# Optimization experiments

Measured on AMD Instinct MI355X. Metric: run time of the kernel, lower is better.

## Reference

```python
"""Hybrid streaming-encoder residual block (DEPTH layers, pre-RMSNorm, parallel gated branches).

Each layer: h = RMSNorm(x); one combined input projection of h feeds three parallel branches
  A: chunked softmax attention (8 heads x 128) over a 9-chunk key band (own chunk + 8 previous),
     per-head QK-RMSNorm, learned per-head bias indexed by clipped relative distance;
  B: RWKV-7 time mixing (16 heads x 64): token-shift lerp, data-dependent decay, in-context
     learning rate, vector-valued delta-rule state update, per-head GroupNorm and bonus term;
  C: cross-attention (4 heads x 256) into 256 RMS-normalised memory tokens, QK-RMSNorm.
Every branch output is multiplied by a SiLU gate path of its own width (from the combined
projection), projected to D_MODEL, merged with per-channel sigmoid gates computed from h
(one gate per branch), then one output projection and the residual add.

Inputs: x (BATCH, SEQ, D_MODEL), mem (BATCH, N_MEM, D_MODEL), per-layer weights stacked on a
leading DEPTH axis. Output: (BATCH, SEQ, D_MODEL).
"""
import numpy as np
import jax
import jax.numpy as jnp
from jax import lax

D_MODEL = 2048
BATCH = 8
SEQ = 2048
DEPTH = 1

CHUNK = 64
N_MEM = 256
NORM_EPS = 1e-6
NEG_INF = -1e30

A_HEADS = 8
A_HEAD_DIM = 128
A_WIDTH = A_HEADS * A_HEAD_DIM
A_LEFT_CHUNKS = 8
A_BAND = (A_LEFT_CHUNKS + 1) * CHUNK
REL_CLIP = 128

B_HEADS = 16
B_HEAD_DIM = 64
B_WIDTH = B_HEADS * B_HEAD_DIM
DECAY_LORA = 64
ICLR_LORA = 64
GN_EPS = 64e-5

C_HEADS = 4
C_HEAD_DIM = 256
C_WIDTH = C_HEADS * C_HEAD_DIM

IN_SPLITS = (A_WIDTH,) * 4 + (B_WIDTH,) * 4 + (DECAY_LORA, ICLR_LORA) + (C_WIDTH,) * 2 + (D_MODEL,) * 3
IN_COLS = sum(IN_SPLITS)


def rms_norm(x, g):
    xf = x.astype(jnp.float32)
    y = xf * lax.rsqrt(jnp.mean(xf * xf, axis=-1, keepdims=True) + NORM_EPS)
    return (y * g.astype(jnp.float32)).astype(x.dtype)


def _rel_index():
    r = np.arange(CHUNK)[:, None]
    m = np.arange(A_BAND)[None, :]
    dist = r + A_LEFT_CHUNKS * CHUNK - m
    return np.clip(dist, -REL_CLIP, REL_CLIP) + REL_CLIP


def chunked_band_attention(q, k, v, rel_bias):
    bsz, s, h, dh = q.shape
    n_chunks = s // CHUNK
    pad = A_LEFT_CHUNKS * CHUNK
    kp = jnp.pad(k, ((0, 0), (pad, 0), (0, 0), (0, 0)))
    vp = jnp.pad(v, ((0, 0), (pad, 0), (0, 0), (0, 0)))
    bias = rel_bias[:, _rel_index()].astype(jnp.float32)
    band_pos = jnp.arange(A_BAND) - pad
    scale = dh ** -0.5

    def one_chunk(c):
        start = c * CHUNK
        qc = lax.dynamic_slice_in_dim(q, start, CHUNK, axis=1)
        kc = lax.dynamic_slice_in_dim(kp, start, A_BAND, axis=1)
        vc = lax.dynamic_slice_in_dim(vp, start, A_BAND, axis=1)
        sc = jnp.einsum('bqhd,bkhd->bhqk', qc, kc, preferred_element_type=jnp.float32) * scale + bias
        valid = (start + band_pos) >= 0
        sc = jnp.where(valid[None, None, None, :], sc, NEG_INF)
        p = jax.nn.softmax(sc, axis=-1)
        return jnp.einsum('bhqk,bkhd->bqhd', p.astype(vc.dtype), vc)

    out = lax.map(one_chunk, jnp.arange(n_chunks))
    return jnp.transpose(out, (1, 0, 2, 3, 4)).reshape(bsz, s, h * dh)


def token_shift_lerp(p, mu):
    prev = jnp.pad(p, ((0, 0), (1, 0), (0, 0)))[:, :-1]
    return p + mu * (prev - p)


def rwkv7_scan(r, decay, k, v, a_vec, b_vec):
    bsz, _, h, n = r.shape

    def step(state, inp):
        r_t, w_t, k_t, v_t, a_t, b_t = inp
        sa = jnp.einsum('bhij,bhj->bhi', state, a_t)
        state = state * w_t[:, :, None, :] + sa[..., None] * b_t[:, :, None, :] + v_t[..., None] * k_t[:, :, None, :]
        return state, jnp.einsum('bhij,bhj->bhi', state, r_t)

    xs = tuple(jnp.moveaxis(t, 1, 0) for t in (r, decay, k, v, a_vec, b_vec))
    s0 = jnp.zeros((bsz, h, n, n), jnp.float32)
    _, out = lax.scan(step, s0, xs)
    return jnp.moveaxis(out, 0, 1)


def rwkv7_time_mix(p_r, p_k, p_v, p_wd, p_ad, mu_rkv, mu_w, mu_a, w0, w2, a0, a2, k_k, k_a, r_k, ln_w, ln_b):
    f = lambda t: t.astype(jnp.float32)
    p_r, p_k, p_v, p_wd, p_ad = f(p_r), f(p_k), f(p_v), f(p_wd), f(p_ad)
    bsz, s, _ = p_r.shape
    r = token_shift_lerp(p_r, f(mu_rkv[0]))
    k = token_shift_lerp(p_k, f(mu_rkv[1]))
    v = token_shift_lerp(p_v, f(mu_rkv[2]))
    wd = token_shift_lerp(p_wd, f(mu_w))
    ad = token_shift_lerp(p_ad, f(mu_a))
    w = -jax.nn.softplus(-(f(w0) + jnp.tanh(wd) @ f(w2))) - 0.5
    decay = jnp.exp(-jnp.exp(w))
    a = jax.nn.sigmoid(f(a0) + ad @ f(a2))
    heads = lambda t: t.reshape(bsz, s, B_HEADS, B_HEAD_DIM)
    kk = heads(k * f(k_k))
    kk = kk * lax.rsqrt(jnp.maximum(jnp.sum(kk * kk, axis=-1, keepdims=True), 1e-24))
    k = k * (1.0 + (a - 1.0) * f(k_a))
    rh, kh, vh, ah, dh = heads(r), heads(k), heads(v), heads(a), heads(decay)
    o = rwkv7_scan(rh, dh, kh, vh, -kk, kk * ah)
    mean = jnp.mean(o, axis=-1, keepdims=True)
    var = jnp.mean(jnp.square(o - mean), axis=-1, keepdims=True)
    o = ((o - mean) * lax.rsqrt(var + GN_EPS)).reshape(bsz, s, B_WIDTH) * f(ln_w) + f(ln_b)
    bonus = jnp.sum(rh * kh * f(r_k), axis=-1, keepdims=True) * vh
    return o + bonus.reshape(bsz, s, B_WIDTH)


def memory_cross_attention(q, mk, mv):
    bsz, s, h, dh = q.shape
    sc = jnp.einsum('bshd,bmhd->bhsm', q, mk, preferred_element_type=jnp.float32) * (dh ** -0.5)
    p = jax.nn.softmax(sc, axis=-1)
    out = jnp.einsum('bhsm,bmhd->bshd', p.astype(mv.dtype), mv)
    return out.reshape(bsz, s, h * dh)


def hybrid_layer(x, mem, norm_g, w_in, a_q_g, a_k_g, a_rel_bias, w_up_a,
                 b_mu_rkv, b_mu_w, b_mu_a, b_w0, b_w2, b_a0, b_a2, b_k_k, b_k_a, b_r_k,
                 b_ln_w, b_ln_b, w_up_b, mem_norm_g, w_mem_kv, c_q_g, c_k_g, w_up_c, w_o):
    bsz, s, _ = x.shape
    h = rms_norm(x, norm_g)
    proj = h @ w_in
    offsets = np.cumsum(np.array(IN_SPLITS))[:-1].tolist()
    (aq, ak, av, az, br, bk, bv, bz, bwd, bad, cq, cz, ga, gb, gc) = jnp.split(proj, offsets, axis=-1)

    aq = rms_norm(aq.reshape(bsz, s, A_HEADS, A_HEAD_DIM), a_q_g)
    ak = rms_norm(ak.reshape(bsz, s, A_HEADS, A_HEAD_DIM), a_k_g)
    av = av.reshape(bsz, s, A_HEADS, A_HEAD_DIM)
    ya = chunked_band_attention(aq, ak, av, a_rel_bias) * jax.nn.silu(az)

    yb = rwkv7_time_mix(br, bk, bv, bwd, bad, b_mu_rkv, b_mu_w, b_mu_a, b_w0, b_w2, b_a0, b_a2,
                        b_k_k, b_k_a, b_r_k, b_ln_w, b_ln_b).astype(x.dtype) * jax.nn.silu(bz)

    m = rms_norm(mem, mem_norm_g)
    mk, mv = jnp.split(m @ w_mem_kv, 2, axis=-1)
    mk = rms_norm(mk.reshape(bsz, N_MEM, C_HEADS, C_HEAD_DIM), c_k_g)
    mv = mv.reshape(bsz, N_MEM, C_HEADS, C_HEAD_DIM)
    cq = rms_norm(cq.reshape(bsz, s, C_HEADS, C_HEAD_DIM), c_q_g)
    yc = memory_cross_attention(cq, mk, mv) * jax.nn.silu(cz)

    merged = (jax.nn.sigmoid(ga) * (ya @ w_up_a)
              + jax.nn.sigmoid(gb) * (yb @ w_up_b)
              + jax.nn.sigmoid(gc) * (yc @ w_up_c))
    return x + merged @ w_o


def setup_inputs(seed: int = 0) -> dict:
    key = jax.random.key(seed)
    ks = jax.random.split(key, 32)
    nrm = lambda k, shape, sc: jax.random.normal(k, shape, jnp.float32) * sc
    L = DEPTH
    return {
        "x": nrm(ks[0], (BATCH, SEQ, D_MODEL), 1.0),
        "mem": nrm(ks[1], (BATCH, N_MEM, D_MODEL), 1.0),
        "norm_g": 1.0 + nrm(ks[2], (L, D_MODEL), 0.1),
        "w_in": nrm(ks[3], (L, D_MODEL, IN_COLS), D_MODEL ** -0.5),
        "a_q_g": 1.0 + nrm(ks[4], (L, A_HEAD_DIM), 0.1),
        "a_k_g": 1.0 + nrm(ks[5], (L, A_HEAD_DIM), 0.1),
        "a_rel_bias": nrm(ks[6], (L, A_HEADS, 2 * REL_CLIP + 1), 0.5),
        "w_up_a": nrm(ks[7], (L, A_WIDTH, D_MODEL), A_WIDTH ** -0.5),
        "b_mu_rkv": jax.random.uniform(ks[8], (L, 3, B_WIDTH), jnp.float32),
        "b_mu_w": jax.random.uniform(ks[9], (L, DECAY_LORA), jnp.float32),
        "b_mu_a": jax.random.uniform(ks[10], (L, ICLR_LORA), jnp.float32),
        "b_w0": jax.random.uniform(ks[11], (L, B_WIDTH), jnp.float32, minval=-3.0, maxval=0.5),
        "b_w2": nrm(ks[12], (L, DECAY_LORA, B_WIDTH), 0.1),
        "b_a0": nrm(ks[13], (L, B_WIDTH), 0.5),
        "b_a2": nrm(ks[14], (L, ICLR_LORA, B_WIDTH), 0.1),
        "b_k_k": 0.85 + nrm(ks[15], (L, B_WIDTH), 0.05),
        "b_k_a": 1.0 + nrm(ks[16], (L, B_WIDTH), 0.05),
        "b_r_k": nrm(ks[17], (L, B_HEADS, B_HEAD_DIM), 0.1),
        "b_ln_w": 1.0 + nrm(ks[18], (L, B_WIDTH), 0.1),
        "b_ln_b": nrm(ks[19], (L, B_WIDTH), 0.02),
        "w_up_b": nrm(ks[20], (L, B_WIDTH, D_MODEL), B_WIDTH ** -0.5),
        "mem_norm_g": 1.0 + nrm(ks[21], (L, D_MODEL), 0.1),
        "w_mem_kv": nrm(ks[22], (L, D_MODEL, 2 * C_WIDTH), D_MODEL ** -0.5),
        "c_q_g": 1.0 + nrm(ks[23], (L, C_HEAD_DIM), 0.1),
        "c_k_g": 1.0 + nrm(ks[24], (L, C_HEAD_DIM), 0.1),
        "w_up_c": nrm(ks[25], (L, C_WIDTH, D_MODEL), C_WIDTH ** -0.5),
        "w_o": nrm(ks[26], (L, D_MODEL, D_MODEL), D_MODEL ** -0.5),
    }


def reference(x, mem, norm_g, w_in, a_q_g, a_k_g, a_rel_bias, w_up_a,
              b_mu_rkv, b_mu_w, b_mu_a, b_w0, b_w2, b_a0, b_a2, b_k_k, b_k_a, b_r_k,
              b_ln_w, b_ln_b, w_up_b, mem_norm_g, w_mem_kv, c_q_g, c_k_g, w_up_c, w_o):
    for l in range(DEPTH):
        x = hybrid_layer(x, mem, norm_g[l], w_in[l], a_q_g[l], a_k_g[l], a_rel_bias[l], w_up_a[l],
                         b_mu_rkv[l], b_mu_w[l], b_mu_a[l], b_w0[l], b_w2[l], b_a0[l], b_a2[l],
                         b_k_k[l], b_k_a[l], b_r_k[l], b_ln_w[l], b_ln_b[l], w_up_b[l],
                         mem_norm_g[l], w_mem_kv[l], c_q_g[l], c_k_g[l], w_up_c[l], w_o[l])
    return x
```

## Files before the change

kernel.hip:

```cpp
#include <hip/hip_runtime.h>
#include <hip/hip_cooperative_groups.h>
#include <cstdio>
namespace cg = cooperative_groups;

#define DI __device__ __forceinline__
#define LAS __attribute__((address_space(3)))
typedef unsigned short bf16_t;
typedef short bf16x8 __attribute__((ext_vector_type(8)));
typedef float f32x2 __attribute__((ext_vector_type(2)));
typedef float f32x4 __attribute__((ext_vector_type(4)));
typedef float f32x16 __attribute__((ext_vector_type(16)));
typedef unsigned u32x2 __attribute__((ext_vector_type(2)));
typedef unsigned u32x4 __attribute__((ext_vector_type(4)));
typedef __bf16 bf16v2 __attribute__((ext_vector_type(2)));

constexpr int T_TOK = 16384, DM = 2048, SEQ = 2048, NB = 8, NMEM = 256;
constexpr int INC = 16512;
constexpr int NTHREADS = 512;
constexpr int LDS_BYTES = 139264;

constexpr size_t SZ_WT = (size_t)INC * DM * 2;
constexpr size_t OFF_WT = 0;
constexpr size_t OFF_WMEM = OFF_WT + SZ_WT;
constexpr size_t OFF_WUA = OFF_WMEM + (size_t)2048 * 2048 * 2;
constexpr size_t OFF_WUB = OFF_WUA + (size_t)2048 * 1024 * 2;
constexpr size_t OFF_WUC = OFF_WUB + (size_t)2048 * 1024 * 2;
constexpr size_t OFF_WO = OFF_WUC + (size_t)2048 * 1024 * 2;
constexpr size_t OFF_H = OFF_WO + (size_t)2048 * 2048 * 2;
constexpr size_t OFF_M = OFF_H + (size_t)T_TOK * 2048 * 2;
constexpr size_t OFF_PA = OFF_M + (size_t)2048 * 2048 * 2;
constexpr size_t OFF_PB = OFF_PA + (size_t)T_TOK * 3072 * 2;
constexpr size_t OFF_PL = OFF_PB + (size_t)T_TOK * 4096 * 2;
constexpr size_t OFF_PC = OFF_PL + (size_t)T_TOK * 256 * 2;
constexpr size_t OFF_VT = OFF_PC + (size_t)T_TOK * 2048 * 2;
constexpr size_t OFF_MK = OFF_VT + (size_t)1024 * T_TOK * 2;
constexpr size_t OFF_MVT = OFF_MK + (size_t)2048 * 1024 * 2;
constexpr size_t OFF_CTR = OFF_MVT + (size_t)1024 * 2048 * 2;
constexpr size_t WS_END = OFF_CTR + 256;
constexpr size_t OFF_MERGED = OFF_PB;
constexpr size_t OFF_SCR = OFF_PB + (size_t)T_TOK * 2048 * 2;
constexpr size_t OFF_G = OFF_PA;
constexpr size_t SCR_PER_WG = 2 * 131072;
constexpr size_t OFF_YA = 0, OFF_YB = (size_t)T_TOK * 1024 * 2, OFF_YC = 2 * OFF_YB;

struct Params {
    const float* in[27];
    float* out;
    unsigned char* ws;
    int G; int pad;
};
enum { I_X = 0, I_MEM, I_NORMG, I_WIN, I_AQG, I_AKG, I_RELB, I_WUPA, I_MURKV, I_MUW, I_MUA, I_W0, I_W2, I_A0, I_A2, I_KK, I_KA, I_RK, I_LNW, I_LNB, I_WUPB,
       I_MEMG, I_WMEMKV, I_CQG, I_CKG, I_WUPC, I_WO };

DI unsigned pack2(float lo, float hi) { f32x2 v = {lo, hi}; bf16v2 b = __builtin_convertvector(v, bf16v2); return __builtin_bit_cast(unsigned, b); }
DI float bflo(unsigned u) { return __uint_as_float(u << 16); }
DI float bfhi(unsigned u) { return __uint_as_float(u & 0xffff0000u); }
DI float sigmoidf_(float x) { return __builtin_amdgcn_rcpf(1.0f + __expf(-x)); }
DI float siluf_(float x) { return x * sigmoidf_(x); }
DI float wave_sum(float v) {
#pragma unroll
    for (int o = 32; o > 0; o >>= 1) v += __shfl_xor(v, o);
    return v;
}
template <int CTRL> DI float dpp_mov(float x) { return __int_as_float(__builtin_amdgcn_update_dpp(0, __float_as_int(x), CTRL, 0xf, 0xf, false)); }
DI float reduce8(float x) {
    x += dpp_mov<0xB1>(x);
    x += dpp_mov<0x4E>(x);
    x += dpp_mov<0x141>(x);
    return x;
}
DI int crow(int i, int h) { return (i & 3) + 8 * (i >> 2) + 4 * h; }
#define MFMA32(a, b, c) __builtin_amdgcn_mfma_f32_32x32x16_bf16((a), (b), (c), 0, 0, 0)

DI void transpose_tile(const float* __restrict__ src, bf16_t* __restrict__ dst, int R, int C, int tr, int tc, float* lds) {
    const int tid = threadIdx.x;
    const int r = tid >> 3, cs = (tid & 7) * 8;
    const float* sp = src + (size_t)(tr * 64 + r) * C + tc * 64 + cs;
    f32x4 v0 = *(const f32x4*)sp, v1 = *(const f32x4*)(sp + 4);
    float* lp = lds + r * 65 + cs;
    lp[0] = v0[0]; lp[1] = v0[1]; lp[2] = v0[2]; lp[3] = v0[3]; lp[4] = v1[0]; lp[5] = v1[1]; lp[6] = v1[2]; lp[7] = v1[3];
    __syncthreads();
    const int c = tid >> 3, ks = (tid & 7) * 8;
    u32x4 o;
    o[0] = pack2(lds[(ks + 0) * 65 + c], lds[(ks + 1) * 65 + c]);
    o[1] = pack2(lds[(ks + 2) * 65 + c], lds[(ks + 3) * 65 + c]);
    o[2] = pack2(lds[(ks + 4) * 65 + c], lds[(ks + 5) * 65 + c]);
    o[3] = pack2(lds[(ks + 6) * 65 + c], lds[(ks + 7) * 65 + c]);
    *(u32x4*)(dst + (size_t)(tc * 64 + c) * R + tr * 64 + ks) = o;
    __syncthreads();
}
DI void rmsnorm_row2048(const float* __restrict__ x, const float* __restrict__ g, bf16_t* __restrict__ out, int lane) {
    f32x4 v[8]; float ss = 0.f;
#pragma unroll
    for (int i = 0; i < 8; ++i) { v[i] = ((const f32x4*)x)[i * 64 + lane]; ss += v[i][0] * v[i][0] + v[i][1] * v[i][1] + v[i][2] * v[i][2] + v[i][3] * v[i][3]; }
    ss = wave_sum(ss);
    const float rstd = rsqrtf(ss * (1.0f / 2048.0f) + 1e-6f);
#pragma unroll
    for (int i = 0; i < 8; ++i) {
        const f32x4 g4 = ((const f32x4*)g)[i * 64 + lane];
        u32x2 o; o[0] = pack2(v[i][0] * rstd * g4[0], v[i][1] * rstd * g4[1]); o[1] = pack2(v[i][2] * rstd * g4[2], v[i][3] * rstd * g4[3]);
        ((u32x2*)out)[i * 64 + lane] = o;
    }
}
DI void phase0(const Params& p, unsigned char* smem) {
    float* lds = (float*)smem;
    const int G = p.G, c = blockIdx.x;
    if (c == 0 && threadIdx.x == 0) { *(unsigned*)(p.ws + OFF_CTR) = 0u; *(unsigned*)(p.ws + OFF_CTR + 64) = 0u; }
    constexpr int N_WIN = 32 * 258, N_SQ = 32 * 32, N_UP = 16 * 32;
    constexpr int NTR = N_WIN + N_SQ + 3 * N_UP + N_SQ;
    for (int u = c; u < NTR; u += G) {
        int l = u;
        if (l < N_WIN) { transpose_tile(p.in[I_WIN], (bf16_t*)(p.ws + OFF_WT), 2048, INC, l & 31, l >> 5, lds); continue; }
        l -= N_WIN;
        if (l < N_SQ) { transpose_tile(p.in[I_WMEMKV], (bf16_t*)(p.ws + OFF_WMEM), 2048, 2048, l & 31, l >> 5, lds); continue; }
        l -= N_SQ;
        if (l < 3 * N_UP) {
            const int w = l / N_UP; l -= w * N_UP;
            const float* src = w == 0 ? p.in[I_WUPA] : (w == 1 ? p.in[I_WUPB] : p.in[I_WUPC]);
            bf16_t* dst = (bf16_t*)(p.ws + (w == 0 ? OFF_WUA : (w == 1 ? OFF_WUB : OFF_WUC)));
            transpose_tile(src, dst, 1024, 2048, l & 15, l >> 4, lds); continue;
        }
        l -= 3 * N_UP;
        transpose_tile(p.in[I_WO], (bf16_t*)(p.ws + OFF_WO), 2048, 2048, l & 31, l >> 5, lds);
    }
    const int wid = threadIdx.x >> 6, lane = threadIdx.x & 63;
    for (int rg = c; rg < (T_TOK + 2048) / 8; rg += G) {
        const int row = rg * 8 + wid;
        if (row < T_TOK) rmsnorm_row2048(p.in[I_X] + (size_t)row * 2048, p.in[I_NORMG], (bf16_t*)(p.ws + OFF_H) + (size_t)row * 2048, lane);
        else rmsnorm_row2048(p.in[I_MEM] + (size_t)(row - T_TOK) * 2048, p.in[I_MEMG], (bf16_t*)(p.ws + OFF_M) + (size_t)(row - T_TOK) * 2048, lane);
    }
}

constexpr int BM = 256, BK = 64, HALF = 128, HTB = HALF * BK * 2;
DI int lds_byte(int r, int c) { const int st = (r >> 4) * 2 + (c >> 5), rr = r & 15, cc = c & 31, ob = rr * 64 + cc * 2; return st * 1024 + (ob ^ (((ob >> 9) & 1) << 5)); }
DI void stage_rc(int b, int& R, int& C) { const int st = b / 1024, sb = b % 1024, swz = sb ^ (((sb >> 9) & 1) << 5); R = (st >> 1) * 16 + swz / 64; C = (st & 1) * 32 + (swz % 64) / 2; }

enum { EPI_BF16 = 0, EPI_UP = 1, EPI_GATE = 2, EPI_SIG = 3, EPI_OUT = 4, EPI_UPG = 5 };
struct Unit { const char* A; const char* B; char* C; int K; int ldc; int kind; int aux; const float* X; const char* Gp; };

DI void epilogue(const f32x4 (&acc)[2][2][4][2], const Unit& u, int wr, int wc, int fr, int fq, int tid, char* scr) {
    if (u.kind == EPI_BF16) {
#pragma unroll
        for (int ai = 0; ai < 2; ++ai)
#pragma unroll
            for (int m = 0; m < 4; ++m) {
                bf16_t* rowp = (bf16_t*)u.C + (size_t)(ai * 128 + wr * 64 + m * 16 + fr) * u.ldc + wc * 32 + 4 * fq;
#pragma unroll
                for (int bj = 0; bj < 2; ++bj)
#pragma unroll
                    for (int n = 0; n < 2; ++n) {
                        const f32x4 a = acc[ai][bj][m][n]; u32x2 o; o[0] = pack2(a[0], a[1]); o[1] = pack2(a[2], a[3]);
                        *(u32x2*)(rowp + bj * 128 + n * 16) = o;
                    }
            }
    } else if (u.kind == EPI_OUT) {
#pragma unroll
        for (int ai = 0; ai < 2; ++ai)
#pragma unroll
            for (int m = 0; m < 4; ++m) {
                const size_t ro = (size_t)(ai * 128 + wr * 64 + m * 16 + fr) * 2048 + wc * 32 + 4 * fq;
#pragma unroll
                for (int bj = 0; bj < 2; ++bj)
#pragma unroll
                    for (int n = 0; n < 2; ++n) {
                        const f32x4 xv = *(const f32x4*)(u.X + ro + bj * 128 + n * 16);
                        *(f32x4*)((float*)u.C + ro + bj * 128 + n * 16) = acc[ai][bj][m][n] + xv;
                    }
            }
    } else if (u.kind == EPI_UP || u.kind == EPI_SIG) {
        const bool sg = u.kind == EPI_SIG;
        u32x2* sp = (u32x2*)(sg ? u.C : scr) + tid;
#pragma unroll
        for (int ai = 0; ai < 2; ++ai)
#pragma unroll
            for (int m = 0; m < 4; ++m) {
                asm volatile("" : "+v"(sp) : : "memory");
#pragma unroll
                for (int bj = 0; bj < 2; ++bj)
#pragma unroll
                    for (int n = 0; n < 2; ++n) {
                        f32x4 a = acc[ai][bj][m][n];
                        if (sg) { a[0] = sigmoidf_(a[0]); a[1] = sigmoidf_(a[1]); a[2] = sigmoidf_(a[2]); a[3] = sigmoidf_(a[3]); }
                        u32x2 o; o[0] = pack2(a[0], a[1]); o[1] = pack2(a[2], a[3]);
                        sp[(bj * 2 + n) * 512] = o;
                    }
                sp += 4 * 512;
            }
    } else {
        u32x2* sp = (u32x2*)scr + tid;
        const bool isg = u.kind == EPI_GATE;
        const u32x2* gp = isg ? (const u32x2*)scr + tid : (const u32x2*)u.Gp + tid;
        const int mode = u.aux;
#pragma unroll
        for (int ai = 0; ai < 2; ++ai)
#pragma unroll
            for (int m = 0; m < 4; ++m) {
                asm volatile("" : "+v"(sp), "+v"(gp) : : "memory");
                __builtin_amdgcn_sched_barrier(0);
                bf16_t* rowp = (bf16_t*)u.C + (size_t)(ai * 128 + wr * 64 + m * 16 + fr) * u.ldc + wc * 32 + 4 * fq;
#pragma unroll
                for (int bj = 0; bj < 2; ++bj)
#pragma unroll
                    for (int n = 0; n < 2; ++n) {
                        const int idx = (bj * 2 + n) * 512;
                        const u32x2 uu = gp[idx];
                        u32x2 mm = {0u, 0u};
                        if (mode != 0) mm = sp[idx + 16384];
                        f32x4 a = acc[ai][bj][m][n];
                        if (isg) { a[0] = sigmoidf_(a[0]); a[1] = sigmoidf_(a[1]); a[2] = sigmoidf_(a[2]); a[3] = sigmoidf_(a[3]); }
                        const float r0 = bflo(mm[0]) + a[0] * bflo(uu[0]);
                        const float r1 = bfhi(mm[0]) + a[1] * bfhi(uu[0]);
                        const float r2 = bflo(mm[1]) + a[2] * bflo(uu[1]);
                        const float r3 = bfhi(mm[1]) + a[3] * bfhi(uu[1]);
// ... 352 lines not shown
        float y[8];
#pragma unroll
        for (int i = 0; i < 8; ++i) {
            const float vv = i < 4 ? v0[i] : v1[i - 4];
            y[i] = ((o[i] - mean) * rstd * lnw[i] + lnb[i] + bs * vv) * siluf_(z[i]);
        }
        u32x4 ov; ov[0] = pack2(y[0], y[1]); ov[1] = pack2(y[2], y[3]); ov[2] = pack2(y[4], y[5]); ov[3] = pack2(y[6], y[7]);
        *(u32x4*)(YB + row * 1024 + ec) = ov;
    };

    if (helper) {
        loadA(0); stepA(0, 0); loadA(1);
        __syncthreads();
        stepB(0);
        __syncthreads();
#pragma unroll 1
        for (int ch = 0; ch < SEQ / 32; ++ch) {
            const int buf = ch & 1;
            if (ch > 0) epi(ch - 1, buf ^ 1);
            if (ch + 1 < SEQ / 32) stepA(ch + 1, buf ^ 1);
            if (ch + 2 < SEQ / 32) loadA(ch + 2);
            __syncthreads();
            if (ch + 1 < SEQ / 32) stepB(buf ^ 1);
            loadZ(ch);
            __syncthreads();
        }
        epi(SEQ / 32 - 1, 1);
        __syncthreads();
    } else {
        const int il = lane >> 3, jl = lane & 7, row0 = (wid & 3) * 16 + il * 2;
        f32x2 S0[4], S1[4];
#pragma unroll
        for (int q = 0; q < 4; ++q) { S0[q] = (f32x2){0.f, 0.f}; S1[q] = (f32x2){0.f, 0.f}; }
        __syncthreads();
        __syncthreads();
#pragma unroll 1
        for (int ch = 0; ch < SEQ / 32; ++ch) {
            const int buf = ch & 1;
            const LAS unsigned char* bp = lds + buf * SB_SIZE + jl * 32;
            const LAS unsigned char* vp = lds + buf * SB_SIZE + SB_V + row0 * 4;
            LAS unsigned char* op = lds + buf * SB_SIZE + SB_O + row0 * 4;
#pragma unroll 1
            for (int half = 0; half < 2; ++half) {
                ScanOps oa, ob;
                scan_load(oa, bp + half * 16 * 256, vp + half * 16 * 256);
#pragma unroll 1
                for (int t = half * 16; t < half * 16 + 16; t += 2) {
                    scan_load(ob, bp + (t + 1) * 256, vp + (t + 1) * 256);
                    scan_step(S0, S1, oa, op + t * 256, jl == 0);
                    scan_load(oa, bp + (t + 2) * 256, vp + (t + 2) * 256);
                    scan_step(S0, S1, ob, op + (t + 1) * 256, jl == 0);
                }
                __syncthreads();
            }
        }
        __syncthreads();
    }
}

template <int HD> struct AttnCfg { static constexpr int KSTR = HD * 2 + 16, VSTR = 136, VROWS = HD, K_OFF = 0, V_OFF = 64 * KSTR, BIAS_OFF = V_OFF + VROWS * VSTR; };

template <int HD>
DI void attn_load_q(bf16x8 (&Qf)[HD / 16], const bf16_t* qrow, const float* g, float scale, int mh) {
    u32x4 raw[HD / 16]; float ss = 0.f;
#pragma unroll
    for (int s = 0; s < HD / 16; ++s) {
        raw[s] = *(const u32x4*)(qrow + 16 * s + 8 * mh);
#pragma unroll
        for (int i = 0; i < 4; ++i) { const float a = bflo(raw[s][i]), bb = bfhi(raw[s][i]); ss += a * a + bb * bb; }
    }
    ss += __shfl_xor(ss, 32);
    const float rstd = rsqrtf(ss * (1.0f / HD) + 1e-6f) * scale;
#pragma unroll
    for (int s = 0; s < HD / 16; ++s) {
        const f32x4 g0 = *(const f32x4*)(g + 16 * s + 8 * mh), g1 = *(const f32x4*)(g + 16 * s + 8 * mh + 4);
        u32x4 o;
        o[0] = pack2(bflo(raw[s][0]) * rstd * g0[0], bfhi(raw[s][0]) * rstd * g0[1]);
        o[1] = pack2(bflo(raw[s][1]) * rstd * g0[2], bfhi(raw[s][1]) * rstd * g0[3]);
        o[2] = pack2(bflo(raw[s][2]) * rstd * g1[0], bfhi(raw[s][2]) * rstd * g1[1]);
        o[3] = pack2(bflo(raw[s][3]) * rstd * g1[2], bfhi(raw[s][3]) * rstd * g1[3]);
        Qf[s] = __builtin_bit_cast(bf16x8, o);
    }
}
template <int HD>
DI void attn_load_k(LAS unsigned char* lds, const bf16_t* ksrc, size_t ldk, const float* gk, int tid) {
    constexpr int EPT = HD / 8;
    const int key = tid >> 3, part = tid & 7;
    const bf16_t* src = ksrc + (size_t)key * ldk + part * EPT;
    u32x4 raw[EPT / 8]; float ss = 0.f;
#pragma unroll
    for (int v = 0; v < EPT / 8; ++v) {
        raw[v] = *(const u32x4*)(src + v * 8);
#pragma unroll
        for (int i = 0; i < 4; ++i) { const float a = bflo(raw[v][i]), bb = bfhi(raw[v][i]); ss += a * a + bb * bb; }
    }
    ss = reduce8(ss);
    const float rstd = rsqrtf(ss * (1.0f / HD) + 1e-6f);
#pragma unroll
    for (int v = 0; v < EPT / 8; ++v) {
        const float* gp = gk + part * EPT + v * 8;
        const f32x4 g0 = *(const f32x4*)gp, g1 = *(const f32x4*)(gp + 4);
        u32x4 o;
        o[0] = pack2(bflo(raw[v][0]) * rstd * g0[0], bfhi(raw[v][0]) * rstd * g0[1]);
        o[1] = pack2(bflo(raw[v][1]) * rstd * g0[2], bfhi(raw[v][1]) * rstd * g0[3]);
        o[2] = pack2(bflo(raw[v][2]) * rstd * g1[0], bfhi(raw[v][2]) * rstd * g1[1]);
        o[3] = pack2(bflo(raw[v][3]) * rstd * g1[2], bfhi(raw[v][3]) * rstd * g1[3]);
        *(LAS u32x4*)(lds + AttnCfg<HD>::K_OFF + key * AttnCfg<HD>::KSTR + (part * EPT + v * 8) * 2) = o;
    }
}
template <int HD>
DI void attn_load_v(LAS unsigned char* lds, const bf16_t* vsrc, size_t ldv, int tid) {
    constexpr int TPR = 512 / HD, KPT = 64 / TPR;
    const int d = tid / TPR, part = tid % TPR;
    const bf16_t* src = vsrc + (size_t)d * ldv + part * KPT;
#pragma unroll
    for (int v = 0; v < KPT / 8; ++v) {
        const u32x4 raw = *(const u32x4*)(src + v * 8);
        LAS unsigned char* dp = lds + AttnCfg<HD>::V_OFF + d * AttnCfg<HD>::VSTR + (part * KPT + v * 8) * 2;
        *(LAS u32x2*)dp = (u32x2){raw[0], raw[1]};
        *(LAS u32x2*)(dp + 8) = (u32x2){raw[2], raw[3]};
    }
}
template <int HD, bool BIAS, bool QLDS>
DI void attn_chunk(const bf16x8 (&Qf)[HD / 16], const LAS unsigned char* qp, f32x16 (&O)[4], float& m_run, float& l_run, const LAS unsigned char* lds, int dbase, int mr, int mh, int qk_delta) {
#pragma unroll 1
    for (int kt = 0; kt < 2; ++kt) {
        f32x16 sc;
#pragma unroll
        for (int i = 0; i < 16; ++i) sc[i] = 0.f;
        const LAS unsigned char* kp = lds + AttnCfg<HD>::K_OFF + (kt * 32 + mr) * AttnCfg<HD>::KSTR + mh * 16;
#pragma unroll
        for (int s = 0; s < HD / 16; ++s) { if ((s & 3) == 0) __builtin_amdgcn_sched_barrier(0); const bf16x8 a = *(const LAS bf16x8*)(kp + s * 32); const bf16x8 qb = QLDS ? *(const LAS bf16x8*)(qp + s * 32) : Qf[s]; sc = MFMA32(a, qb, sc); }
        float mx = -1e30f;
#pragma unroll
        for (int i = 0; i < 16; ++i) {
            if (BIAS) {
                int dist = qk_delta + mr - (kt * 32 + crow(i, mh));
                dist = dist < -128 ? -128 : (dist > 128 ? 128 : dist);
                sc[i] += *(const LAS float*)(lds + AttnCfg<HD>::BIAS_OFF + (dist + 128) * 4);
            }
            mx = fmaxf(mx, sc[i]);
        }
        mx = fmaxf(mx, __shfl_xor(mx, 32));
        const float m_new = fmaxf(m_run, mx), alpha = __expf(m_run - m_new);
        float ls = 0.f;
#pragma unroll
        for (int i = 0; i < 16; ++i) { const float pv = __expf(sc[i] - m_new); sc[i] = pv; ls += pv; }
        l_run = l_run * alpha + ls; m_run = m_new;
#pragma unroll
        for (int dt = 0; dt < 4; ++dt)
#pragma unroll
            for (int i = 0; i < 16; ++i) O[dt][i] *= alpha;
#pragma unroll
        for (int s2 = 0; s2 < 2; ++s2) {
            u32x4 pk;
#pragma unroll
            for (int j = 0; j < 4; ++j) pk[j] = pack2(sc[8 * s2 + 2 * j], sc[8 * s2 + 2 * j + 1]);
            const bf16x8 pb = __builtin_bit_cast(bf16x8, pk);
#pragma unroll
            for (int dt = 0; dt < 4; ++dt) {
                const LAS unsigned char* vp = lds + AttnCfg<HD>::V_OFF + (dbase + dt * 32 + mr) * AttnCfg<HD>::VSTR + (kt * 32 + 16 * s2 + 4 * mh) * 2;
                const u32x2 lo = *(const LAS u32x2*)vp, hi = *(const LAS u32x2*)(vp + 16);
                const u32x4 va = {lo[0], lo[1], hi[0], hi[1]};
                O[dt] = MFMA32(__builtin_bit_cast(bf16x8, va), pb, O[dt]);
            }
        }
    }
}
DI void attn_store(const f32x16 (&O)[4], float l_run, const bf16_t* zrow, bf16_t* yrow, int mh) {
    const float lt = l_run + __shfl_xor(l_run, 32);
    const float inv = 1.0f / lt;
#pragma unroll
    for (int dt = 0; dt < 4; ++dt)
#pragma unroll
        for (int g = 0; g < 4; ++g) {
            const int d = dt * 32 + 8 * g + 4 * mh;
            const u32x2 zz = *(const u32x2*)(zrow + d);
            u32x2 o;
            o[0] = pack2(O[dt][4 * g] * inv * siluf_(bflo(zz[0])), O[dt][4 * g + 1] * inv * siluf_(bfhi(zz[0])));
            o[1] = pack2(O[dt][4 * g + 2] * inv * siluf_(bflo(zz[1])), O[dt][4 * g + 3] * inv * siluf_(bfhi(zz[1])));
            *(u32x2*)(yrow + d) = o;
        }
}

DI void attnA_item(const Params& p, unsigned char* smem, int item) {
    const int b = item >> 6, head = (item >> 3) & 7, cgp = item & 7;
    int tid = threadIdx.x; asm volatile("" : "+v"(tid));
    const int wid = tid >> 6, lane = tid & 63, mr = lane & 31, mh = lane >> 5;
    LAS unsigned char* lds = (LAS unsigned char*)smem;
    const bf16_t* PA = (const bf16_t*)(p.ws + OFF_PA);
    const bf16_t* VT = (const bf16_t*)(p.ws + OFF_VT);
    bf16_t* YA = (bf16_t*)((char*)p.out + OFF_YA);
    const int cw = cgp * 4 + (wid >> 1), qt = wid & 1;
    const size_t qrow = (size_t)b * SEQ + cw * 64 + qt * 32 + mr;
    if (tid < 257) *(LAS float*)(lds + AttnCfg<128>::BIAS_OFF + tid * 4) = p.in[I_RELB][head * 257 + tid];
    bf16x8 Qf[8];
    attn_load_q<128>(Qf, PA + qrow * 3072 + head * 128, p.in[I_AQG], 0.08838834764831845f, mh);
    f32x16 O[4];
#pragma unroll
    for (int dt = 0; dt < 4; ++dt)
#pragma unroll
        for (int i = 0; i < 16; ++i) O[dt][i] = 0.f;
    float m_run = -1e30f, l_run = 0.f;
    for (int kc = cgp * 4 - 8; kc <= cgp * 4 + 3; ++kc) {
        if (kc < 0) continue;
        __syncthreads();
        attn_load_k<128>(lds, PA + ((size_t)b * SEQ + kc * 64) * 3072 + 1024 + head * 128, 3072, p.in[I_AKG], tid);
        attn_load_v<128>(lds, VT + (size_t)(head * 128) * T_TOK + (size_t)b * SEQ + kc * 64, T_TOK, tid);
        __syncthreads();
        if (kc >= cw - 8 && kc <= cw)
            attn_chunk<128, true, false>(Qf, lds, O, m_run, l_run, lds, 0, mr, mh, (cw - kc) * 64 + qt * 32);
    }
    attn_store(O, l_run, PA + qrow * 3072 + 2048 + head * 128, YA + qrow * 1024 + head * 128, mh);
    __syncthreads();
    if (tid == 0) __hip_atomic_fetch_add((unsigned*)(p.ws + OFF_CTR + 64), 1u, __ATOMIC_RELAXED, __HIP_MEMORY_SCOPE_AGENT);
}
DI void attnC_item(const Params& p, unsigned char* smem, int item) {
    const int b = item >> 6, hc = (item >> 4) & 3, qg = item & 15;
    int tid = threadIdx.x; asm volatile("" : "+v"(tid));
    const int wid = tid >> 6, lane = tid & 63, mr = lane & 31, mh = lane >> 5;
    LAS unsigned char* lds = (LAS unsigned char*)smem;
    const bf16_t* PC = (const bf16_t*)(p.ws + OFF_PC);
    const bf16_t* MK = (const bf16_t*)(p.ws + OFF_MK);
    const bf16_t* MVT = (const bf16_t*)(p.ws + OFF_MVT);
    bf16_t* YC = (bf16_t*)((char*)p.out + OFF_YC);
    const int qt = wid >> 1, dh = wid & 1;
    const size_t qrow = (size_t)b * SEQ + qg * 128 + qt * 32 + mr;
    constexpr int Q_OFF = AttnCfg<256>::V_OFF + 256 * AttnCfg<256>::VSTR;
    __syncthreads();
    {
        bf16x8 Qf[16];
        attn_load_q<256>(Qf, PC + qrow * 2048 + hc * 256, p.in[I_CQG], 0.0625f, mh);
        if (dh == 0) {
#pragma unroll
            for (int s = 0; s < 16; ++s) *(LAS bf16x8*)(lds + Q_OFF + (qt * 32 + mr) * 528 + s * 32 + mh * 16) = Qf[s];
        }
    }
    const LAS unsigned char* qp = lds + Q_OFF + (qt * 32 + mr) * 528 + mh * 16;
    bf16x8 Qd[16];
    f32x16 O[4];
#pragma unroll
    for (int dt = 0; dt < 4; ++dt)
#pragma unroll
        for (int i = 0; i < 16; ++i) O[dt][i] = 0.f;
    float m_run = -1e30f, l_run = 0.f;
    for (int kc = 0; kc < 4; ++kc) {
        __syncthreads();
        attn_load_k<256>(lds, MK + ((size_t)b * NMEM + kc * 64) * 1024 + hc * 256, 1024, p.in[I_CKG], tid);
        attn_load_v<256>(lds, MVT + (size_t)(hc * 256) * 2048 + (size_t)b * NMEM + kc * 64, 2048, tid);
        __syncthreads();
        attn_chunk<256, false, true>(Qd, qp, O, m_run, l_run, lds, dh * 128, mr, mh, 0);
    }
    attn_store(O, l_run, PC + qrow * 2048 + 1024 + hc * 256 + dh * 128, YC + qrow * 1024 + hc * 256 + dh * 128, mh);
    __syncthreads();
}
DI void phase2(const Params& p, unsigned char* smem) {
    const int c = blockIdx.x;
    if (c < 128) scan_item(p, smem, c);
    for (int it = c + p.G; it < 128 && c < 128; it += p.G) scan_item(p, smem, it);
    unsigned* ctr = (unsigned*)(p.ws + OFF_CTR);
    LAS int* sitem = (LAS int*)((LAS unsigned char*)smem + LDS_BYTES - 16);
    auto fetch = [&]() -> int {
        __syncthreads();
        if (threadIdx.x == 0) *sitem = (int)atomicAdd(ctr, 1u);
        __syncthreads();
        return *sitem;
    };
    int item = fetch();
    while (item < 512) { attnA_item(p, smem, item); item = fetch(); }
    while (item < 1024) { attnC_item(p, smem, item - 512); item = fetch(); }
    if (blockIdx.x >= 128 && p.G == 256) {
        if (threadIdx.x == 0) { while (__hip_atomic_load((unsigned*)(p.ws + OFF_CTR + 64), __ATOMIC_RELAXED, __HIP_MEMORY_SCOPE_AGENT) < 512u) __builtin_amdgcn_s_sleep(8); }
        __syncthreads();
        gemm_phase<5>((LAS unsigned char*)smem, p);
    }
}

__global__ void __launch_bounds__(NTHREADS) hybrid_fwd(Params p) {
    extern __shared__ __attribute__((aligned(16))) unsigned char smem[];
    cg::grid_group grid = cg::this_grid();
#ifndef PHMASK
#define PHMASK 31
#endif
    if (PHMASK & 1) phase0(p, smem);
    grid.sync();
    if (PHMASK & 2) gemm_phase<1>((LAS unsigned char*)smem, p);
    grid.sync();
    if (PHMASK & 4) phase2(p, smem);
    grid.sync();
    if (PHMASK & 8) gemm_phase<3>((LAS unsigned char*)smem, p);
    grid.sync();
    if (PHMASK & 16) gemm_phase<4>((LAS unsigned char*)smem, p);
}

extern "C" void kernel_launch(void* const* d_in, const int* in_sizes, int n_in, void* d_out, int out_size, void* d_ws, size_t ws_size, hipStream_t stream) {
    static int grid_blocks = 0;
    if (grid_blocks == 0) {
        if (n_in != 27 || ws_size < WS_END || out_size != T_TOK * DM) { fprintf(stderr, "kernel_launch: unexpected shapes (n_in %d ws %zu out %d)\n", n_in, ws_size, out_size); grid_blocks = -1; return; }
        int dev = 0, cus = 0, per_cu = 0;
        hipGetDevice(&dev);
        hipDeviceGetAttribute(&cus, hipDeviceAttributeMultiprocessorCount, dev);
        if (hipFuncSetAttribute((const void*)hybrid_fwd, hipFuncAttributeMaxDynamicSharedMemorySize, LDS_BYTES) != hipSuccess) { fprintf(stderr, "kernel_launch: hipFuncSetAttribute failed\n"); grid_blocks = -1; return; }
        if (hipOccupancyMaxActiveBlocksPerMultiprocessor(&per_cu, (const void*)hybrid_fwd, NTHREADS, LDS_BYTES) != hipSuccess || per_cu < 1) { fprintf(stderr, "kernel_launch: occupancy query failed (%d)\n", per_cu); grid_blocks = -1; return; }
        grid_blocks = cus * 1;
        if (grid_blocks != 256) { fprintf(stderr, "kernel_launch: built for 256 CUs, found %d\n", cus); grid_blocks = -1; return; }
    }
    if (grid_blocks < 0) return;
    Params p{};
    for (int i = 0; i < 27; ++i) p.in[i] = (const float*)d_in[i];
    p.out = (float*)d_out; p.ws = (unsigned char*)d_ws; p.G = grid_blocks; p.pad = 0;
    void* args[] = {&p};
    hipError_t e = hipLaunchCooperativeKernel((const void*)hybrid_fwd, dim3(grid_blocks), dim3(NTHREADS), args, LDS_BYTES, stream);
    if (e != hipSuccess) fprintf(stderr, "cooperative launch failed: %s (grid %d)\n", hipGetErrorString(e), grid_blocks);
}
```

Baseline: 2.029 ms.

## Software-pipeline transposes, RMSNorm rows and attention K/V loads; use exp2 softmax

The weight transposes and RMSNorm rows in phase0 are now double-buffered, so the next tile's global loads are issued before the current tile is stored. Attention K/V chunks are prefetched into registers while the current chunk is computed, which removes one barrier-separated load stage per chunk. Softmax moves to exp2 by folding log2(e) into the Q scale and the bias, and skips the rescale of O when no lane's running max changes. Chunks far enough away use a constant clipped bias. The cost is higher register pressure from the prefetch buffers, which may lower occupancy.

```diff
diff --git a/kernel.hip b/kernel.hip
--- a/kernel.hip
+++ b/kernel.hip
@@ -72,27 +72,34 @@
 DI int crow(int i, int h) { return (i & 3) + 8 * (i >> 2) + 4 * h; }
 #define MFMA32(a, b, c) __builtin_amdgcn_mfma_f32_32x32x16_bf16((a), (b), (c), 0, 0, 0)
 
-DI void transpose_tile(const float* __restrict__ src, bf16_t* __restrict__ dst, int R, int C, int tr, int tc, float* lds) {
-    const int tid = threadIdx.x;
+struct TrTile { const float* src; bf16_t* dst; int R, C, tr, tc; };
+DI void tr_load(const TrTile& t, f32x4& v0, f32x4& v1, int tid) {
     const int r = tid >> 3, cs = (tid & 7) * 8;
-    const float* sp = src + (size_t)(tr * 64 + r) * C + tc * 64 + cs;
-    f32x4 v0 = *(const f32x4*)sp, v1 = *(const f32x4*)(sp + 4);
+    const float* sp = t.src + (size_t)(t.tr * 64 + r) * t.C + t.tc * 64 + cs;
+    v0 = *(const f32x4*)sp; v1 = *(const f32x4*)(sp + 4);
+}
+DI void tr_to_lds(const f32x4& v0, const f32x4& v1, float* lds, int tid) {
+    const int r = tid >> 3, cs = (tid & 7) * 8;
     float* lp = lds + r * 65 + cs;
     lp[0] = v0[0]; lp[1] = v0[1]; lp[2] = v0[2]; lp[3] = v0[3]; lp[4] = v1[0]; lp[5] = v1[1]; lp[6] = v1[2]; lp[7] = v1[3];
-    __syncthreads();
+}
+DI void tr_store(const TrTile& t, const float* lds, int tid) {
     const int c = tid >> 3, ks = (tid & 7) * 8;
     u32x4 o;
     o[0] = pack2(lds[(ks + 0) * 65 + c], lds[(ks + 1) * 65 + c]);
     o[1] = pack2(lds[(ks + 2) * 65 + c], lds[(ks + 3) * 65 + c]);
     o[2] = pack2(lds[(ks + 4) * 65 + c], lds[(ks + 5) * 65 + c]);
     o[3] = pack2(lds[(ks + 6) * 65 + c], lds[(ks + 7) * 65 + c]);
-    *(u32x4*)(dst + (size_t)(tc * 64 + c) * R + tr * 64 + ks) = o;
-    __syncthreads();
-}
-DI void rmsnorm_row2048(const float* __restrict__ x, const float* __restrict__ g, bf16_t* __restrict__ out, int lane) {
-    f32x4 v[8]; float ss = 0.f;
-#pragma unroll
-    for (int i = 0; i < 8; ++i) { v[i] = ((const f32x4*)x)[i * 64 + lane]; ss += v[i][0] * v[i][0] + v[i][1] * v[i][1] + v[i][2] * v[i][2] + v[i][3] * v[i][3]; }
+    *(u32x4*)(t.dst + (size_t)(t.tc * 64 + c) * t.R + t.tr * 64 + ks) = o;
+}
+DI void rms_load(f32x4 (&v)[8], const float* __restrict__ x, int lane) {
+#pragma unroll
+    for (int i = 0; i < 8; ++i) v[i] = ((const f32x4*)x)[i * 64 + lane];
+}
+DI void rms_finish(const f32x4 (&v)[8], const float* __restrict__ g, bf16_t* __restrict__ out, int lane) {
+    float ss = 0.f;
+#pragma unroll
+    for (int i = 0; i < 8; ++i) ss += v[i][0] * v[i][0] + v[i][1] * v[i][1] + v[i][2] * v[i][2] + v[i][3] * v[i][3];
     ss = wave_sum(ss);
     const float rstd = rsqrtf(ss * (1.0f / 2048.0f) + 1e-6f);
 #pragma unroll
@@ -108,27 +115,56 @@
     if (c == 0 && threadIdx.x == 0) { *(unsigned*)(p.ws + OFF_CTR) = 0u; *(unsigned*)(p.ws + OFF_CTR + 64) = 0u; }
     constexpr int N_WIN = 32 * 258, N_SQ = 32 * 32, N_UP = 16 * 32;
     constexpr int NTR = N_WIN + N_SQ + 3 * N_UP + N_SQ;
-    for (int u = c; u < NTR; u += G) {
+    const int tid = threadIdx.x;
+    auto tile_of = [&](int u, TrTile& t) {
         int l = u;
-        if (l < N_WIN) { transpose_tile(p.in[I_WIN], (bf16_t*)(p.ws + OFF_WT), 2048, INC, l & 31, l >> 5, lds); continue; }
+        if (l < N_WIN) { t = {p.in[I_WIN], (bf16_t*)(p.ws + OFF_WT), 2048, INC, l & 31, l >> 5}; return; }
         l -= N_WIN;
-        if (l < N_SQ) { transpose_tile(p.in[I_WMEMKV], (bf16_t*)(p.ws + OFF_WMEM), 2048, 2048, l & 31, l >> 5, lds); continue; }
+        if (l < N_SQ) { t = {p.in[I_WMEMKV], (bf16_t*)(p.ws + OFF_WMEM), 2048, 2048, l & 31, l >> 5}; return; }
         l -= N_SQ;
         if (l < 3 * N_UP) {
             const int w = l / N_UP; l -= w * N_UP;
-            const float* src = w == 0 ? p.in[I_WUPA] : (w == 1 ? p.in[I_WUPB] : p.in[I_WUPC]);
-            bf16_t* dst = (bf16_t*)(p.ws + (w == 0 ? OFF_WUA : (w == 1 ? OFF_WUB : OFF_WUC)));
-            transpose_tile(src, dst, 1024, 2048, l & 15, l >> 4, lds); continue;
+            t = {w == 0 ? p.in[I_WUPA] : (w == 1 ? p.in[I_WUPB] : p.in[I_WUPC]), (bf16_t*)(p.ws + (w == 0 ? OFF_WUA : (w == 1 ? OFF_WUB : OFF_WUC))), 1024, 2048, l & 15, l >> 4}; return;
         }
         l -= 3 * N_UP;
-        transpose_tile(p.in[I_WO], (bf16_t*)(p.ws + OFF_WO), 2048, 2048, l & 31, l >> 5, lds);
-    }
-    const int wid = threadIdx.x >> 6, lane = threadIdx.x & 63;
-    for (int rg = c; rg < (T_TOK + 2048) / 8; rg += G) {
-        const int row = rg * 8 + wid;
-        if (row < T_TOK) rmsnorm_row2048(p.in[I_X] + (size_t)row * 2048, p.in[I_NORMG], (bf16_t*)(p.ws + OFF_H) + (size_t)row * 2048, lane);
-        else rmsnorm_row2048(p.in[I_MEM] + (size_t)(row - T_TOK) * 2048, p.in[I_MEMG], (bf16_t*)(p.ws + OFF_M) + (size_t)(row - T_TOK) * 2048, lane);
-    }
+        t = {p.in[I_WO], (bf16_t*)(p.ws + OFF_WO), 2048, 2048, l & 31, l >> 5};
+    };
+    {
+        TrTile cur, nxt; f32x4 v0, v1;
+        int u = c, par = 0;
+        if (u < NTR) { tile_of(u, cur); tr_load(cur, v0, v1, tid); }
+        for (; u < NTR; u += G) {
+            float* buf = lds + par * (64 * 65);
+            tr_to_lds(v0, v1, buf, tid);
+            const bool more = u + G < NTR;
+            if (more) { tile_of(u + G, nxt); tr_load(nxt, v0, v1, tid); }
+            __syncthreads();
+            tr_store(cur, buf, tid);
+            cur = nxt; par ^= 1;
+        }
+    }
+    {
+        const int wid = tid >> 6, lane = tid & 63;
+        auto row_ptrs = [&](int row, const float*& x, const float*& g, bf16_t*& o) {
+            if (row < T_TOK) { x = p.in[I_X] + (size_t)row * 2048; g = p.in[I_NORMG]; o = (bf16_t*)(p.ws + OFF_H) + (size_t)row * 2048; }
+            else { x = p.in[I_MEM] + (size_t)(row - T_TOK) * 2048; g = p.in[I_MEMG]; o = (bf16_t*)(p.ws + OFF_M) + (size_t)(row - T_TOK) * 2048; }
+        };
+        constexpr int NRG = (T_TOK + 2048) / 8;
+        f32x4 va[8], vb[8];
+        const float* x; const float* g; bf16_t* o;
+        int rg = c;
+        if (rg < NRG) { row_ptrs(rg * 8 + wid, x, g, o); rms_load(va, x, lane); }
+        for (; rg < NRG; rg += 2 * G) {
+            const float* x2; const float* g2; bf16_t* o2;
+            const bool m1 = rg + G < NRG;
+            if (m1) { row_ptrs((rg + G) * 8 + wid, x2, g2, o2); rms_load(vb, x2, lane); }
+            rms_finish(va, g, o, lane);
+            const bool m2 = rg + 2 * G < NRG;
+            if (m2) { row_ptrs((rg + 2 * G) * 8 + wid, x, g, o); rms_load(va, x, lane); }
+            if (m1) rms_finish(vb, g2, o2, lane);
+        }
+    }
+    __syncthreads();
 }
 
 constexpr int BM = 256, BK = 64, HALF = 128, HTB = HALF * BK * 2;
@@ -647,18 +683,29 @@
         Qf[s] = __builtin_bit_cast(bf16x8, o);
     }
 }
+template <int HD> struct KVRegs { u32x4 k[HD / 64]; u32x4 v[HD == 128 ? 2 : 4]; };
 template <int HD>
-DI void attn_load_k(LAS unsigned char* lds, const bf16_t* ksrc, size_t ldk, const float* gk, int tid) {
+DI void attn_fetch(KVRegs<HD>& R, const bf16_t* ksrc, size_t ldk, const bf16_t* vsrc, size_t ldv, int tid) {
     constexpr int EPT = HD / 8;
     const int key = tid >> 3, part = tid & 7;
     const bf16_t* src = ksrc + (size_t)key * ldk + part * EPT;
-    u32x4 raw[EPT / 8]; float ss = 0.f;
-#pragma unroll
-    for (int v = 0; v < EPT / 8; ++v) {
-        raw[v] = *(const u32x4*)(src + v * 8);
-#pragma unroll
-        for (int i = 0; i < 4; ++i) { const float a = bflo(raw[v][i]), bb = bfhi(raw[v][i]); ss += a * a + bb * bb; }
-    }
+#pragma unroll
+    for (int v = 0; v < EPT / 8; ++v) R.k[v] = *(const u32x4*)(src + v * 8);
+    constexpr int TPR = 512 / HD, KPT = 64 / TPR;
+    const int d = tid / TPR, vpart = tid % TPR;
+    const bf16_t* vs = vsrc + (size_t)d * ldv + vpart * KPT;
+#pragma unroll
+    for (int v = 0; v < KPT / 8; ++v) R.v[v] = *(const u32x4*)(vs + v * 8);
+}
+template <int HD>
+DI void attn_commit(const KVRegs<HD>& R, LAS unsigned char* lds, const float* gk, int tid) {
+    constexpr int EPT = HD / 8;
+    const int key = tid >> 3, part = tid & 7;
+    float ss = 0.f;
+#pragma unroll
+    for (int v = 0; v < EPT / 8; ++v)
+#pragma unroll
+        for (int i = 0; i < 4; ++i) { const float a = bflo(R.k[v][i]), bb = bfhi(R.k[v][i]); ss += a * a + bb * bb; }
     ss = reduce8(ss);
     const float rstd = rsqrtf(ss * (1.0f / HD) + 1e-6f);
 #pragma unroll
@@ -666,24 +713,19 @@
         const float* gp = gk + part * EPT + v * 8;
         const f32x4 g0 = *(const f32x4*)gp, g1 = *(const f32x4*)(gp + 4);
         u32x4 o;
-        o[0] = pack2(bflo(raw[v][0]) * rstd * g0[0], bfhi(raw[v][0]) * rstd * g0[1]);
-        o[1] = pack2(bflo(raw[v][1]) * rstd * g0[2], bfhi(raw[v][1]) * rstd * g0[3]);
-        o[2] = pack2(bflo(raw[v][2]) * rstd * g1[0], bfhi(raw[v][2]) * rstd * g1[1]);
-        o[3] = pack2(bflo(raw[v][3]) * rstd * g1[2], bfhi(raw[v][3]) * rstd * g1[3]);
+        o[0] = pack2(bflo(R.k[v][0]) * rstd * g0[0], bfhi(R.k[v][0]) * rstd * g0[1]);
+        o[1] = pack2(bflo(R.k[v][1]) * rstd * g0[2], bfhi(R.k[v][1]) * rstd * g0[3]);
+        o[2] = pack2(bflo(R.k[v][2]) * rstd * g1[0], bfhi(R.k[v][2]) * rstd * g1[1]);
+        o[3] = pack2(bflo(R.k[v][3]) * rstd * g1[2], bfhi(R.k[v][3]) * rstd * g1[3]);
         *(LAS u32x4*)(lds + AttnCfg<HD>::K_OFF + key * AttnCfg<HD>::KSTR + (part * EPT + v * 8) * 2) = o;
     }
-}
-template <int HD>
-DI void attn_load_v(LAS unsigned char* lds, const bf16_t* vsrc, size_t ldv, int tid) {
     constexpr int TPR = 512 / HD, KPT = 64 / TPR;
-    const int d = tid / TPR, part = tid % TPR;
-    const bf16_t* src = vsrc + (size_t)d * ldv + part * KPT;
+    const int d = tid / TPR, vpart = tid % TPR;
 #pragma unroll
     for (int v = 0; v < KPT / 8; ++v) {
-        const u32x4 raw = *(const u32x4*)(src + v * 8);
-        LAS unsigned char* dp = lds + AttnCfg<HD>::V_OFF + d * AttnCfg<HD>::VSTR + (part * KPT + v * 8) * 2;
-        *(LAS u32x2*)dp = (u32x2){raw[0], raw[1]};
-        *(LAS u32x2*)(dp + 8) = (u32x2){raw[2], raw[3]};
+        LAS unsigned char* dp = lds + AttnCfg<HD>::V_OFF + d * AttnCfg<HD>::VSTR + (vpart * KPT + v * 8) * 2;
+        *(LAS u32x2*)dp = (u32x2){R.v[v][0], R.v[v][1]};
+        *(LAS u32x2*)(dp + 8) = (u32x2){R.v[v][2], R.v[v][3]};
     }
 }
 template <int HD, bool BIAS, bool QLDS>
@@ -697,25 +739,35 @@
 #pragma unroll
         for (int s = 0; s < HD / 16; ++s) { if ((s & 3) == 0) __builtin_amdgcn_sched_barrier(0); const bf16x8 a = *(const LAS bf16x8*)(kp + s * 32); const bf16x8 qb = QLDS ? *(const LAS bf16x8*)(qp + s * 32) : Qf[s]; sc = MFMA32(a, qb, sc); }
         float mx = -1e30f;
-#pragma unroll
-        for (int i = 0; i < 16; ++i) {
-            if (BIAS) {
-                int dist = qk_delta + mr - (kt * 32 + crow(i, mh));
-                dist = dist < -128 ? -128 : (dist > 128 ? 128 : dist);
-                sc[i] += *(const LAS float*)(lds + AttnCfg<HD>::BIAS_OFF + (dist + 128) * 4);
+        if (BIAS) {
+            if (qk_delta >= 192) {
+                const float cb = *(const LAS float*)(lds + AttnCfg<HD>::BIAS_OFF + 256 * 4);
+#pragma unroll
+                for (int i = 0; i < 16; ++i) sc[i] += cb;
+            } else {
+#pragma unroll
+                for (int i = 0; i < 16; ++i) {
+                    int dist = qk_delta + mr - (kt * 32 + crow(i, mh));
+                    dist = dist < -128 ? -128 : (dist > 128 ? 128 : dist);
+                    sc[i] += *(const LAS float*)(lds + AttnCfg<HD>::BIAS_OFF + (dist + 128) * 4);
+                }
             }
-            mx = fmaxf(mx, sc[i]);
-        }
+        }
+#pragma unroll
+        for (int i = 0; i < 16; ++i) mx = fmaxf(mx, sc[i]);
         mx = fmaxf(mx, __shfl_xor(mx, 32));
-        const float m_new = fmaxf(m_run, mx), alpha = __expf(m_run - m_new);
+        const float m_new = fmaxf(m_run, mx), alpha = __builtin_amdgcn_exp2f(m_run - m_new);
         float ls = 0.f;
 #pragma unroll
-        for (int i = 0; i < 16; ++i) { const float pv = __expf(sc[i] - m_new); sc[i] = pv; ls += pv; }
-        l_run = l_run * alpha + ls; m_run = m_new;
-#pragma unroll
-        for (int dt = 0; dt < 4; ++dt)
-#pragma unroll
-            for (int i = 0; i < 16; ++i) O[dt][i] *= alpha;
+        for (int i = 0; i < 16; ++i) { const float pv = __builtin_amdgcn_exp2f(sc[i] - m_new); sc[i] = pv; ls += pv; }
+        l_run = l_run * alpha + ls;
+        if (__builtin_amdgcn_ballot_w64(m_new > m_run) != 0ull) {
+#pragma unroll
+            for (int dt = 0; dt < 4; ++dt)
+#pragma unroll
+                for (int i = 0; i < 16; ++i) O[dt][i] *= alpha;
+        }
+        m_run = m_new;
 #pragma unroll
         for (int s2 = 0; s2 < 2; ++s2) {
             u32x4 pk;
@@ -758,21 +810,25 @@
     bf16_t* YA = (bf16_t*)((char*)p.out + OFF_YA);
     const int cw = cgp * 4 + (wid >> 1), qt = wid & 1;
     const size_t qrow = (size_t)b * SEQ + cw * 64 + qt * 32 + mr;
-    if (tid < 257) *(LAS float*)(lds + AttnCfg<128>::BIAS_OFF + tid * 4) = p.in[I_RELB][head * 257 + tid];
+    if (tid < 257) *(LAS float*)(lds + AttnCfg<128>::BIAS_OFF + tid * 4) = p.in[I_RELB][head * 257 + tid] * 1.4426950408889634f;
     bf16x8 Qf[8];
-    attn_load_q<128>(Qf, PA + qrow * 3072 + head * 128, p.in[I_AQG], 0.08838834764831845f, mh);
+    attn_load_q<128>(Qf, PA + qrow * 3072 + head * 128, p.in[I_AQG], 0.08838834764831845f * 1.4426950408889634f, mh);
     f32x16 O[4];
 #pragma unroll
     for (int dt = 0; dt < 4; ++dt)
 #pragma unroll
         for (int i = 0; i < 16; ++i) O[dt][i] = 0.f;
     float m_run = -1e30f, l_run = 0.f;
-    for (int kc = cgp * 4 - 8; kc <= cgp * 4 + 3; ++kc) {
-        if (kc < 0) continue;
-        __syncthreads();
-        attn_load_k<128>(lds, PA + ((size_t)b * SEQ + kc * 64) * 3072 + 1024 + head * 128, 3072, p.in[I_AKG], tid);
-        attn_load_v<128>(lds, VT + (size_t)(head * 128) * T_TOK + (size_t)b * SEQ + kc * 64, T_TOK, tid);
-        __syncthreads();
+    const int kc0 = cgp * 4 - 8 < 0 ? 0 : cgp * 4 - 8, kc1 = cgp * 4 + 3;
+    const bf16_t* kbase = PA + (size_t)b * SEQ * 3072 + 1024 + head * 128;
+    const bf16_t* vbase = VT + (size_t)(head * 128) * T_TOK + (size_t)b * SEQ;
+    KVRegs<128> R;
+    attn_fetch<128>(R, kbase + (size_t)kc0 * 64 * 3072, 3072, vbase + kc0 * 64, T_TOK, tid);
+    for (int kc = kc0; kc <= kc1; ++kc) {
+        __syncthreads();
+        attn_commit<128>(R, lds, p.in[I_AKG], tid);
+        __syncthreads();
+        if (kc < kc1) attn_fetch<128>(R, kbase + (size_t)(kc + 1) * 64 * 3072, 3072, vbase + (kc + 1) * 64, T_TOK, tid);
         if (kc >= cw - 8 && kc <= cw)
             attn_chunk<128, true, false>(Qf, lds, O, m_run, l_run, lds, 0, mr, mh, (cw - kc) * 64 + qt * 32);
     }
@@ -795,7 +851,7 @@
     __syncthreads();
     {
         bf16x8 Qf[16];
-        attn_load_q<256>(Qf, PC + qrow * 2048 + hc * 256, p.in[I_CQG], 0.0625f, mh);
+        attn_load_q<256>(Qf, PC + qrow * 2048 + hc * 256, p.in[I_CQG], 0.0625f * 1.4426950408889634f, mh);
         if (dh == 0) {
 #pragma unroll
             for (int s = 0; s < 16; ++s) *(LAS bf16x8*)(lds + Q_OFF + (qt * 32 + mr) * 528 + s * 32 + mh * 16) = Qf[s];
@@ -809,11 +865,15 @@
 #pragma unroll
         for (int i = 0; i < 16; ++i) O[dt][i] = 0.f;
     float m_run = -1e30f, l_run = 0.f;
+    const bf16_t* kbase = MK + (size_t)b * NMEM * 1024 + hc * 256;
+    const bf16_t* vbase = MVT + (size_t)(hc * 256) * 2048 + (size_t)b * NMEM;
+    KVRegs<256> R;
+    attn_fetch<256>(R, kbase, 1024, vbase, 2048, tid);
     for (int kc = 0; kc < 4; ++kc) {
         __syncthreads();
-        attn_load_k<256>(lds, MK + ((size_t)b * NMEM + kc * 64) * 1024 + hc * 256, 1024, p.in[I_CKG], tid);
-        attn_load_v<256>(lds, MVT + (size_t)(hc * 256) * 2048 + (size_t)b * NMEM + kc * 64, 2048, tid);
-        __syncthreads();
+        attn_commit<256>(R, lds, p.in[I_CKG], tid);
+        __syncthreads();
+        if (kc < 3) attn_fetch<256>(R, kbase + (size_t)(kc + 1) * 64 * 1024, 1024, vbase + (kc + 1) * 64, 2048, tid);
         attn_chunk<256, false, true>(Qd, qp, O, m_run, l_run, lds, dh * 128, mr, mh, 0);
     }
     attn_store(O, l_run, PC + qrow * 2048 + 1024 + hc * 256 + dh * 128, YC + qrow * 1024 + hc * 256 + dh * 128, mh);
```

Measured after the change: 2.019 ms. No clear change (-0.5%).
